# Kernel optimization log

Measured on AMD Instinct MI355X. Metric: run time of the kernel, lower is better.

The kernel has to match this reference:

```python
import math
import jax
import jax.numpy as jnp
from jax import lax

D_MODEL = 1024
BATCH = 16
SEQ = 256
DEPTH = 2
DEC_BATCH = 2
DEC_SEQ = 1024
PAST_LEN = 256

GRID_W = 64
N_EVEN = (DEPTH + 1) // 2
N_ODD = DEPTH // 2

ATTN_HEADS = 8
ATTN_KV_HEADS = 2
HEAD_DIM = 64
ROPE_THETA = 10000.0
Q_BLOCK = 128
ATTN_Q_DIM = ATTN_HEADS * HEAD_DIM
ATTN_KV_DIM = ATTN_KV_HEADS * HEAD_DIM

SSD_HEADS = 8
SSD_HEAD_DIM = 64
SSD_D_INNER = SSD_HEADS * SSD_HEAD_DIM
SSD_GROUPS = 2
SSD_STATE = 64
SSD_CONV_K = 5
SSD_CHUNK = 128
SSD_CONV_DIM = SSD_D_INNER + 2 * SSD_GROUPS * SSD_STATE

AB_IN_DIM = ATTN_Q_DIM + 2 * ATTN_KV_DIM + SSD_D_INNER + SSD_CONV_DIM + 2 * SSD_HEADS
AB_SPLITS = (ATTN_Q_DIM, ATTN_Q_DIM + ATTN_KV_DIM, ATTN_Q_DIM + 2 * ATTN_KV_DIM,
             ATTN_Q_DIM + 2 * ATTN_KV_DIM + SSD_D_INNER,
             ATTN_Q_DIM + 2 * ATTN_KV_DIM + SSD_D_INNER + SSD_CONV_DIM)
AB_MIX_DIM = ATTN_Q_DIM + SSD_D_INNER

RWKV_HEAD_DIM = 64
RWKV_HEADS = D_MODEL // RWKV_HEAD_DIM
R_DECAY = 64
R_AAA = 64
R_GATE = 128

FFN_DIM = (((8 * D_MODEL + 2) // 3 + 255) // 256) * 256

RMS_EPS = 1e-6
GN_EPS = 64e-5
L2_EPS = 1e-12
F32 = jnp.float32


def rmsnorm(x, g, eps=RMS_EPS):
    xf = x.astype(F32)
    y = xf * lax.rsqrt(jnp.mean(xf * xf, axis=-1, keepdims=True) + eps)
    return (y * g.astype(F32)).astype(x.dtype)


def ada_params(cvec, w, b):
    m = jnp.einsum('...d,de->...e', jax.nn.silu(cvec), w) + b
    return jnp.split(m[..., None, :], 6, axis=-1)


def modulate(h, shift, scale):
    return h * (1 + scale) + shift


def swiglu(h, w_gate, w_up, w_down):
    hid = jax.nn.silu(jnp.einsum('btd,df->btf', h, w_gate)) * jnp.einsum('btd,df->btf', h, w_up)
    return jnp.einsum('btf,fd->btd', hid, w_down)


def grid_rope(n_tokens):
    rows = n_tokens // GRID_W
    row = jnp.repeat(jnp.arange(rows, dtype=F32), GRID_W)
    col = jnp.tile(jnp.arange(GRID_W, dtype=F32), rows)
    n_freq = HEAD_DIM // 4
    inv_freq = ROPE_THETA ** (-jnp.arange(n_freq, dtype=F32) / n_freq)
    ang = jnp.concatenate([row[:, None] * inv_freq, col[:, None] * inv_freq], axis=-1)
    return jnp.cos(ang), jnp.sin(ang)


def apply_rope(x, cos, sin):
    xf = x.astype(F32)
    x1, x2 = jnp.split(xf, 2, axis=-1)
    c = cos[None, :, None, :]
    s = sin[None, :, None, :]
    return jnp.concatenate([x1 * c - x2 * s, x1 * s + x2 * c], axis=-1).astype(x.dtype)


def block_attention(q, k, v):
    b, n, nh, d = q.shape
    kvh = k.shape[2]
    grp = nh // kvh
    nb = n // Q_BLOCK
    qb = jnp.moveaxis(q.reshape(b, nb, Q_BLOCK, kvh, grp, d), 1, 0)
    scale = d ** -0.5

    def one_block(qblk):
        s = jnp.einsum('bqkgd,bskd->bkgqs', qblk, k).astype(F32) * scale
        p = jax.nn.softmax(s, axis=-1).astype(v.dtype)
        return jnp.einsum('bkgqs,bskd->bqkgd', p, v)

    o = lax.map(one_block, qb)
    return jnp.moveaxis(o, 0, 1).reshape(b, n, nh * d)


def centred_dwconv(x, w, b):
    pad = SSD_CONV_K // 2
    n = x.shape[1]
    xp = jnp.pad(x, ((0, 0), (pad, pad), (0, 0)))
    y = b
    for i in range(SSD_CONV_K):
        y = y + xp[:, i:i + n] * w[i]
    return y


def ssd_chunked(x, dt, A, bm, cm, h0):
    b, n, nh, hp = x.shape
    ng, ns = bm.shape[2], bm.shape[3]
    L = SSD_CHUNK
    nc = n // L
    bh = jnp.repeat(bm.astype(F32), nh // ng, axis=2).reshape(b, nc, L, nh, ns)
    ch = jnp.repeat(cm.astype(F32), nh // ng, axis=2).reshape(b, nc, L, nh, ns)
    xdt = (x.astype(F32) * dt[..., None]).reshape(b, nc, L, nh, hp)
    a_cs = jnp.cumsum((dt * A).reshape(b, nc, L, nh), axis=2)
    lower = jnp.tril(jnp.ones((L, L), dtype=bool))[None, None, :, :, None]
    seg = jnp.exp(jnp.where(lower, a_cs[:, :, :, None, :] - a_cs[:, :, None, :, :], -jnp.inf))
    scores = jnp.einsum('bclhn,bcshn->bclsh', ch, bh) * seg
    y_diag = jnp.einsum('bclsh,bcshp->bclhp', scores, xdt)
    decay_end = jnp.exp(a_cs[:, :, -1:, :] - a_cs)
    chunk_states = jnp.einsum('bclhn,bclhp->bchpn', bh * decay_end[..., None], xdt)
    chunk_decay = jnp.exp(a_cs[:, :, -1, :])

    def carry_step(h, inp):
        st, dec = inp
        return h * dec[:, :, None, None] + st, h

    h_final, h_in = lax.scan(carry_step, h0.astype(F32),
                             (jnp.moveaxis(chunk_states, 1, 0), jnp.moveaxis(chunk_decay, 1, 0)))
    h_in = jnp.moveaxis(h_in, 0, 1)
    y_off = jnp.einsum('bclhn,bchpn->bclhp', ch * jnp.exp(a_cs)[..., None], h_in)
    return (y_diag + y_off).reshape(b, n, nh, hp), h_final


def mixer_ab(h, w_in, w_out, q_g, k_g, conv_w, conv_b, dt_bias, a_log, d_skip, ssd_g,
             rope, ctx_k, ctx_v, h0_f, h0_b):
    b, n, _ = h.shape
    proj = jnp.einsum('btd,de->bte', h, w_in)
    q, k, v, z, xbc, dt = jnp.split(proj, AB_SPLITS, axis=-1)
    q = rmsnorm(q.reshape(b, n, ATTN_HEADS, HEAD_DIM), q_g)
    k = rmsnorm(k.reshape(b, n, ATTN_KV_HEADS, HEAD_DIM), k_g)
    v = v.reshape(b, n, ATTN_KV_HEADS, HEAD_DIM)
    if rope is not None:
        q = apply_rope(q, rope[0], rope[1])
        k = apply_rope(k, rope[0], rope[1])
    if ctx_k is None:
        keys, vals = k, v
    else:
        keys = jnp.concatenate([ctx_k.astype(k.dtype), k], axis=1)
        vals = jnp.concatenate([ctx_v.astype(v.dtype), v], axis=1)
    attn = block_attention(q, keys, vals)
    xbc = jax.nn.silu(centred_dwconv(xbc, conv_w, conv_b))
    xs, bm, cm = jnp.split(xbc, [SSD_D_INNER, SSD_D_INNER + SSD_GROUPS * SSD_STATE], axis=-1)
    xs = xs.reshape(b, n, SSD_HEADS, SSD_HEAD_DIM)
    bm = bm.reshape(b, n, SSD_GROUPS, SSD_STATE)
    cm = cm.reshape(b, n, SSD_GROUPS, SSD_STATE)
    dt = jax.nn.softplus(dt.astype(F32).reshape(b, n, 2, SSD_HEADS) + dt_bias.astype(F32))
    A = -jnp.exp(a_log.astype(F32))
    y_f, hf = ssd_chunked(xs, dt[:, :, 0], A[0], bm, cm, h0_f)
    y_b, hb = ssd_chunked(xs[:, ::-1], dt[:, ::-1, 1], A[1], bm[:, ::-1], cm[:, ::-1], h0_b)
    y = y_f + y_b[:, ::-1] + d_skip.astype(F32)[:, None] * xs.astype(F32)
    y = rmsnorm(y.reshape(b, n, SSD_D_INNER) * jax.nn.silu(z.astype(F32)), ssd_g).astype(h.dtype)
    out = jnp.einsum('bte,ed->btd', jnp.concatenate([attn.astype(h.dtype), y], axis=-1), w_out)
    return out, k, v, hf, hb


def centred_shift(x):
    prev = jnp.pad(x, ((0, 0), (1, 0), (0, 0)))[:, :-1]
    nxt = jnp.pad(x, ((0, 0), (0, 1), (0, 0)))[:, 1:]
    return prev - x, nxt - x


def split_heads(t):
    return t.reshape(t.shape[:-1] + (RWKV_HEADS, RWKV_HEAD_DIM))


def rwkv7_scan(r, w, k, v, kk, a, s0):
    def step(S, inp):
        r_t, w_t, k_t, v_t, kk_t, a_t = inp
        sa = jnp.einsum('bhvk,bhk->bhv', S, kk_t)
        S = (S * w_t[:, :, None, :] - sa[..., None] * (kk_t * a_t)[:, :, None, :]
             + v_t[..., None] * k_t[:, :, None, :])
        return S, jnp.einsum('bhvk,bhk->bhv', S, r_t)

    xs = tuple(jnp.moveaxis(t, 1, 0) for t in (r, w, k, v, kk, a))
    s_final, y = lax.scan(step, s0.astype(F32), xs)
    return jnp.moveaxis(y, 0, 1), s_final


def mixer_rwkv(h, mu, w_r, w_k, w_v, w0, w1, w2, a0, a1, a2, g1, g2, k_k, k_a, r_k, ln_g, ln_b, w_o,
               s0_f, s0_b):
    b, n, _ = h.shape
    dp, dn = centred_shift(h)
    xmix = h[:, :, None, :] + dp[:, :, None, :] * mu[0] + dn[:, :, None, :] * mu[1]
    xr, xw, xk, xv, xa, xg = (xmix[:, :, i] for i in range(6))
    r = jnp.einsum('btd,de->bte', xr, w_r).astype(F32)
    k = jnp.einsum('btd,de->bte', xk, w_k).astype(F32)
    v = jnp.einsum('btd,de->bte', xv, w_v).astype(F32)
    wl = w0[:, None, None, :] + jnp.einsum('jbtr,jrd->jbtd', jnp.tanh(jnp.einsum('btd,jdr->jbtr', xw, w1)), w2)
    decay = jnp.exp(-jnp.exp(-jax.nn.softplus(-wl.astype(F32)) - 0.5))
    a = jax.nn.sigmoid((a0[:, None, None, :]
                        + jnp.einsum('jbtr,jrd->jbtd', jnp.einsum('btd,jdr->jbtr', xa, a1), a2)).astype(F32))
    g = jnp.einsum('btr,rd->btd', jax.nn.sigmoid(jnp.einsum('btd,dr->btr', xg, g1)), g2).astype(F32)
    kk = split_heads(k * k_k.astype(F32))
    kk = kk * lax.rsqrt(jnp.sum(kk * kk, axis=-1, keepdims=True) + L2_EPS)
    k_dir = split_heads(k[None] * (1 + (a - 1) * k_a.astype(F32)))
    rh, vh, a_h, w_h = split_heads(r), split_heads(v), split_heads(a), split_heads(decay)
    y_f, s_f = rwkv7_scan(rh, w_h[0], k_dir[0], vh, kk, a_h[0], s0_f)
    y_b, s_b = rwkv7_scan(rh[:, ::-1], w_h[1][:, ::-1], k_dir[1][:, ::-1], vh[:, ::-1], kk[:, ::-1],
                          a_h[1][:, ::-1], s0_b)
    y = y_f + y_b[:, ::-1]
    mean = jnp.mean(y, axis=-1, keepdims=True)
    var = jnp.mean(jnp.square(y - mean), axis=-1, keepdims=True)
# ... rest of the reference not shown
```

## Files before the change

kernel.hip:

```cpp
#include <hip/hip_runtime.h>
#include <cstdio>
#include <cstdint>

#ifndef MK_N_LAUNCHES
#define MK_N_LAUNCHES 1
#endif

#define LAS __attribute__((address_space(3)))
#define GAS __attribute__((address_space(1)))
typedef _Float16 h16;
typedef _Float16 h16x2 __attribute__((ext_vector_type(2)));
typedef _Float16 h16x4 __attribute__((ext_vector_type(4)));
typedef _Float16 h16x8 __attribute__((ext_vector_type(8)));
typedef float f32x4 __attribute__((ext_vector_type(4)));
typedef float f32x2 __attribute__((ext_vector_type(2)));
typedef unsigned u32x4 __attribute__((ext_vector_type(4)));

constexpr int D = 1024, NTOK = 6144, NCTX = 4096, FF = 2816;
constexpr int PROJ_LD = 2176;
constexpr int NPH = 21;
constexpr int NWAVES = 8, NTHREADS = 512;

constexpr size_t MiB = 1u << 20;
constexpr size_t WS_CTL = 0, CTL_ZERO_BYTES = 32768;
// ... 127 lines not shown
        const unsigned gen = old / nloc;
        if (old + 1u == (gen + 1u) * nloc) {
            __builtin_amdgcn_fence(__ATOMIC_RELEASE, "agent");
            asm volatile("s_waitcnt vmcnt(0)" ::: "memory");
            const unsigned og = xb_add(&bar[XB_TOP], 1u);
            const unsigned tg = og / nx;
            if (og + 1u == (tg + 1u) * nx) xb_add(&bar[XB_TOPGEN], 1u);
            else XB_SPIN(xb_ld(&bar[XB_TOPGEN]) == tg, bar);
            __builtin_amdgcn_fence(__ATOMIC_ACQUIRE, "agent");
            xb_add(&bar[XB_XGEN(b.x)], 1u);
            asm volatile("s_waitcnt vmcnt(0)" ::: "memory");
        } else {
            XB_SPIN(xb_ld(&bar[XB_XGEN(b.x)]) == gen, bar);
            __builtin_amdgcn_fence(__ATOMIC_ACQUIRE, "agent");
            asm volatile("s_waitcnt vmcnt(0)" ::: "memory");
        }
    }
    __syncthreads();
}

struct GemmTile { const h16* A; int lda; const h16* Bt; int ldb; int K; int m0, n0; };
constexpr int GEMM_STAGE_BYTES = 49152;

template <int BM>
__device__ __forceinline__ void gemm_tile(const Ctx& c, const GemmTile& g, f32x4 (&acc)[BM / 64][4]) {
    constexpr int MF = BM / 64, WM = BM / 4;
    LAS unsigned char* lds = c.lds;
    const int tid = c.tid, lane = c.lane, wave = c.wave;
    const int wm = wave >> 1, wn = wave & 1;
    const int srow = tid >> 3, schunk = (tid & 7) ^ (srow & 7);
    const h16* gA = g.A + (size_t)(g.m0 + srow) * g.lda + schunk * 8;
    const h16* gB = g.Bt + (size_t)(g.n0 + srow) * g.ldb + schunk * 8;
    const size_t stepA = (size_t)64 * g.lda, stepB = (size_t)64 * g.ldb;
    const unsigned ldsw = (unsigned)wave * 1024u;
    const int fr = lane & 15, fq = lane >> 4;
    int offA[2], offB[2];
#pragma unroll
    for (int s = 0; s < 2; ++s) {
        offA[s] = (wm * WM + fr) * 128 + (((s * 4 + fq) ^ (fr & 7)) << 4);
        offB[s] = 32768 + (wn * 64 + fr) * 128 + (((s * 4 + fq) ^ (fr & 7)) << 4);
    }
#pragma unroll
    for (int i = 0; i < MF; ++i)
#pragma unroll
        for (int j = 0; j < 4; ++j) acc[i][j] = (f32x4){0.f, 0.f, 0.f, 0.f};
    const int nk = g.K >> 6;
#define GEMM_STAGE(kt, buf) do { \
        _Pragma("unroll") for (int _p = 0; _p < MF; ++_p) \
            __builtin_amdgcn_global_load_lds((const unsigned*)(gA + _p * stepA + (size_t)(kt) * 64), (LAS unsigned*)(lds + (buf) * GEMM_STAGE_BYTES + _p * 8192 + ldsw), 16, 0, 0); \
        _Pragma("unroll") for (int _p = 0; _p < 2; ++_p) \
            __builtin_amdgcn_global_load_lds((const unsigned*)(gB + _p * stepB + (size_t)(kt) * 64), (LAS unsigned*)(lds + (buf) * GEMM_STAGE_BYTES + 32768 + _p * 8192 + ldsw), 16, 0, 0); \
    } while (0)
    GEMM_STAGE(0, 0);
    if (nk > 1) GEMM_STAGE(1, 1);
    int cur = 0;
    for (int kt = 0; kt < nk; ++kt) {
        if (kt + 1 < nk) { if (MF == 4) asm volatile("s_waitcnt vmcnt(6)" ::: "memory"); else asm volatile("s_waitcnt vmcnt(5)" ::: "memory"); }
        else asm volatile("s_waitcnt vmcnt(0)" ::: "memory");
        asm volatile("s_waitcnt lgkmcnt(0)" ::: "memory");
        __builtin_amdgcn_s_barrier();
        asm volatile("" ::: "memory");
        if (kt + 2 < nk) { const int nb = cur >= 1 ? cur - 1 : 2; GEMM_STAGE(kt + 2, nb); }
        const LAS unsigned char* lb = lds + cur * GEMM_STAGE_BYTES;
#pragma unroll
        for (int s = 0; s < 2; ++s) {
            h16x8 af[MF], bf[4];
#pragma unroll
            for (int i = 0; i < MF; ++i) af[i] = *(const LAS h16x8*)(lb + offA[s] + i * 2048);
#pragma unroll
            for (int j = 0; j < 4; ++j) bf[j] = *(const LAS h16x8*)(lb + offB[s] + j * 2048);
#pragma unroll
            for (int i = 0; i < MF; ++i)
#pragma unroll
                for (int j = 0; j < 4; ++j) acc[i][j] = __builtin_amdgcn_mfma_f32_16x16x32_f16(bf[j], af[i], acc[i][j], 0, 0, 0);
        }
        cur = cur == 2 ? 0 : cur + 1;
    }
    asm volatile("s_waitcnt lgkmcnt(0)" ::: "memory");
    __builtin_amdgcn_s_barrier();
    asm volatile("" ::: "memory");
#undef GEMM_STAGE
}

__device__ __forceinline__ void tr_item(const float* W, int ldw, int nvalid, int k0, int n0, h16* dst, int ldd, int drow0, LAS float* scr, int lane) {
    const int c4 = lane & 7, kr = lane >> 3;
    const bool ok = (n0 + 4 * c4) < nvalid;
#pragma unroll
    for (int i = 0; i < 8; ++i) {
        const int kk = kr + 8 * i;
        const f32x4 v = ok ? *(const f32x4*)(W + (size_t)(k0 + kk) * ldw + n0 + 4 * c4) : (f32x4){0.f, 0.f, 0.f, 0.f};
        LAS float* s = scr + kk * 33 + 4 * c4;
        s[0] = v[0]; s[1] = v[1]; s[2] = v[2]; s[3] = v[3];
    }
    asm volatile("s_waitcnt lgkmcnt(0)" ::: "memory");
    const int cch = lane & 7;
#pragma unroll
    for (int j = 0; j < 4; ++j) {
        const int n = (lane >> 3) + 8 * j; const LAS float* s = scr + (8 * cch) * 33 + n;
        h16x8 o;
#pragma unroll
        for (int e = 0; e < 8; ++e) o[e] = (h16)s[e * 33];
        *(h16x8*)(dst + (size_t)(drow0 + n) * ldd + k0 + 8 * cch) = o;
    }
    asm volatile("s_waitcnt lgkmcnt(0)" ::: "memory");
}
struct TrJob { const float* src; int K, N, ldw, nvalid; h16* dst; int ldd, kind, base; };
__device__ __forceinline__ int tr_job(const Params& p, int j, TrJob& J) {
    unsigned char* ws = p.ws;
    switch (j) {
    case 0: J = {p.in[I_WIN], 1024, 2176, 2064, 2064, (h16*)(ws + WS_WIN), 1024, 0, 0}; break;
    case 1: J = {p.in[I_WOUT], 1024, 1024, 1024, 1024, (h16*)(ws + WS_WOUT), 1024, 0, 0}; break;
    case 2: case 3: J = {p.in[I_WG] + (size_t)(j - 2) * 1024 * 2816, 1024, 2816, 2816, 2816, (h16*)(ws + WS_WGU) + (size_t)(j - 2) * 5632 * 1024, 1024, 1, 0}; break;
    case 4: case 5: J = {p.in[I_WU] + (size_t)(j - 4) * 1024 * 2816, 1024, 2816, 2816, 2816, (h16*)(ws + WS_WGU) + (size_t)(j - 4) * 5632 * 1024, 1024, 2, 0}; break;
    case 6: case 7: J = {p.in[I_WD] + (size_t)(j - 6) * 2816 * 1024, 2816, 1024, 1024, 1024, (h16*)(ws + WS_WDN) + (size_t)(j - 6) * 1024 * 2816, 2816, 0, 0}; break;
    case 8: J = {p.in[I_WR], 1024, 1024, 1024, 1024, (h16*)(ws + WS_WRKV), 1024, 0, 0}; break;
    case 9: J = {p.in[I_WK], 1024, 1024, 1024, 1024, (h16*)(ws + WS_WRKV), 1024, 0, 1024}; break;
    case 10: J = {p.in[I_WV], 1024, 1024, 1024, 1024, (h16*)(ws + WS_WRKV), 1024, 0, 2048}; break;
    case 11: case 12: J = {p.in[I_W1] + (size_t)(j - 11) * 1024 * 64, 1024, 64, 64, 64, (h16*)(ws + WS_WRKV), 1024, 0, 3072 + 64 * (j - 11)}; break;
    case 13: case 14: J = {p.in[I_A1] + (size_t)(j - 13) * 1024 * 64, 1024, 64, 64, 64, (h16*)(ws + WS_WRKV), 1024, 0, 3072 + 128 + 64 * (j - 13)}; break;
    case 15: J = {p.in[I_G1], 1024, 128, 128, 128, (h16*)(ws + WS_WRKV), 1024, 0, 3072 + 256}; break;
    case 16: J = {p.in[I_WO], 1024, 1024, 1024, 1024, (h16*)(ws + WS_WO), 1024, 0, 0}; break;
    case 17: case 18: J = {p.in[I_W2] + (size_t)(j - 17) * 64 * 1024, 64, 1024, 1024, 1024, (h16*)(ws + WS_W2T) + (size_t)(j - 17) * 1024 * 64, 64, 0, 0}; break;
    case 19: case 20: J = {p.in[I_A2] + (size_t)(j - 19) * 64 * 1024, 64, 1024, 1024, 1024, (h16*)(ws + WS_A2T) + (size_t)(j - 19) * 1024 * 64, 64, 0, 0}; break;
    default: J = {p.in[I_G2], 128, 1024, 1024, 1024, (h16*)(ws + WS_G2T), 128, 0, 0}; break;
    }
    return (J.K / 64) * (J.N / 32);
}
constexpr int N_TRJOBS = 22;

__device__ __forceinline__ void ada_unit(const Params& p, const Ctx& c, int u) {
    LAS float* sc = (LAS float*)c.lds;
    LAS float* red = (LAS float*)(c.lds + 16384);
    const int layer = u / 96, cb = u % 96;
    __syncthreads();
    for (int i = c.tid; i < 3072; i += NTHREADS) {
        const int k = i >> 10, d = i & 1023;
        const float v = (k == 0) ? p.in[I_CCTX][d] : p.in[I_C][(k - 1) * 1024 + d];
        sc[i] = silu_f(v);
    }
    __syncthreads();
    const int tx = c.tid & 15, dg = c.tid >> 4;
    const float* w = p.in[I_MODW] + (size_t)layer * 1024 * 6144 + (size_t)(dg * 32) * 6144 + cb * 64 + tx * 4;
    f32x4 a0 = {0, 0, 0, 0}, a1 = a0, a2 = a0;
#pragma unroll 8
    for (int d = 0; d < 32; ++d) {
        const f32x4 wv = *(const f32x4*)(w + (size_t)d * 6144);
        const int dd = dg * 32 + d;
        a0 += wv * sc[dd]; a1 += wv * sc[1024 + dd]; a2 += wv * sc[2048 + dd];
    }
    *(LAS f32x4*)(red + (dg * 3 + 0) * 64 + tx * 4) = a0;
    *(LAS f32x4*)(red + (dg * 3 + 1) * 64 + tx * 4) = a1;
    *(LAS f32x4*)(red + (dg * 3 + 2) * 64 + tx * 4) = a2;
    __syncthreads();
    if (c.tid < 192) {
        const int k = c.tid >> 6, col = c.tid & 63;
        float s = p.in[I_MODB][layer * 6144 + cb * 64 + col];
#pragma unroll 8
        for (int g = 0; g < 32; ++g) s += red[(g * 3 + k) * 64 + col];
        ((float*)(p.ws + WS_ADA))[(layer * 3 + k) * 6144 + cb * 64 + col] = s;
    }
}

constexpr int N_CONV_ITEMS = 11392, N_CONV_UNITS = N_CONV_ITEMS / 64;
__device__ __forceinline__ void conv_unit(const Params& p, const Ctx& c, int u) {
    LAS float* scr = (LAS float*)(c.lds + c.wave * 16384);
    __syncthreads();
// ... 155 lines not shown
        const int r2 = lat ? row - NCTX : row;
        const int t = lat ? (r2 & 1023) : (r2 & 255), T = lat ? 1024 : 256;
        const float* a = ada + (size_t)(3 + stream_of(row)) * 6144;
        f32x4 h0[4], hp[4], hn[4];
        load_row(X + (size_t)row * D, lane, h0);
        const float r0 = row_rstd(h0);
        const bool hasp = t > 0, hasn = t < T - 1;
        float rp = 0.f, rn = 0.f;
        if (hasp) { load_row(X + (size_t)(row - 1) * D, lane, hp); rp = row_rstd(hp); }
        if (hasn) { load_row(X + (size_t)(row + 1) * D, lane, hn); rn = row_rstd(hn); }
#pragma unroll
        for (int j = 0; j < 4; ++j) {
            const int col = 256 * j + 4 * lane;
            const f32x4 gg = *(const f32x4*)(g + col), sh = *(const f32x4*)(a + col), sc = *(const f32x4*)(a + 1024 + col);
            const f32x4 m = gg * (sc + 1.f);
            const f32x4 hh = h0[j] * r0 * m + sh;
            f32x4 dp = -hh, dn = -hh;
            if (hasp) dp = (hp[j] * rp * m + sh) - hh;
            if (hasn) dn = (hn[j] * rn * m + sh) - hh;
#pragma unroll
            for (int i = 0; i < 6; ++i) {
                const f32x4 m0 = *(const f32x4*)(p.in[I_MU] + i * 1024 + col), m1 = *(const f32x4*)(p.in[I_MU] + (6 + i) * 1024 + col);
                *(h16x4*)(xm + ((size_t)i * NTOK + row) * D + col) = cvt4(hh + dp * m0 + dn * m1);
            }
        }
    }
}

template <int N> __device__ __forceinline__ float dpp_row_shr1(float x) {
    return __builtin_bit_cast(float, __builtin_amdgcn_update_dpp(0x3f800000, __builtin_bit_cast(int, x), 0x110 + N, 0xf, 0xf, false));
}
__device__ __forceinline__ float dpp_bcast15(float x) {
    return __builtin_bit_cast(float, __builtin_amdgcn_update_dpp(0, __builtin_bit_cast(int, x), 0x150 + 15, 0xf, 0xf, false));
}
template <int J> struct TriSolve {
    static __device__ __forceinline__ void run(float (&Tm)[4], const float (&nL)[16]) {
#pragma unroll
        for (int cc = 0; cc < 4; ++cc) { float src_ = Tm[cc]; fmac_bc_safe<J>(Tm[cc], src_, nL[J]); }
        if constexpr (J < 14) TriSolve<J + 1>::run(Tm, nL);
    }
};
__device__ __forceinline__ void phase_rwkvprep(const Params& p, const Ctx& c) {
    const int gw = c.bid * NWAVES + c.wave, NGW = c.G * NWAVES, lane = c.lane;
    const int i = lane & 15, g = lane >> 4;
    LAS unsigned char* scr = c.lds + c.wave * 8192;
    const h16* r16 = (const h16*)(p.ws + WS_R16); const h16* k16 = (const h16*)(p.ws + WS_K16);
    float* bonus = (float*)(p.ws + WS_BONUS);
    for (int item = gw; item < 2 * 384 * 16; item += NGW) {
        const int h = item & 15, rbg = (item >> 4) % 384, dir = item / (16 * 384);
        const int row0 = rbg * 16, row = row0 + (dir ? 15 - i : i);
        h16* dec = (h16*)(p.ws + WS_DEC16) + (size_t)dir * NTOK * D; h16* a16 = (h16*)(p.ws + WS_A16) + (size_t)dir * NTOK * D;
        float kv[16], rv[16], wv[16], av[16];
#pragma unroll
        for (int q = 0; q < 4; ++q) {
            const size_t o = (size_t)row * D + h * 64 + 16 * q + 4 * g;
            const h16x4 k4 = *(const h16x4*)(k16 + o), r4 = *(const h16x4*)(r16 + o), d4 = *(const h16x4*)(dec + o), a4 = *(const h16x4*)(a16 + o);
#pragma unroll
            for (int jj = 0; jj < 4; ++jj) { kv[4 * q + jj] = (float)k4[jj]; rv[4 * q + jj] = (float)r4[jj]; wv[4 * q + jj] = 1.f - (float)d4[jj]; av[4 * q + jj] = (float)a4[jj]; }
        }
        float kap[16], ss = 0.f;
#pragma unroll
        for (int q = 0; q < 4; ++q) {
            const f32x4 kkw = *(const f32x4*)(p.in[I_KKW] + h * 64 + 16 * q + 4 * g);
#pragma unroll
            for (int jj = 0; jj < 4; ++jj) { kap[4 * q + jj] = kv[4 * q + jj] * kkw[jj]; ss += kap[4 * q + jj] * kap[4 * q + jj]; }
        }
        ss = rowsum4(ss);
        const float rn = rsqrtf(ss + 1e-12f);
        float bon = 0.f;
        float beta[16], kt[16];
#pragma unroll
        for (int q = 0; q < 4; ++q) {
            const f32x4 ka4 = *(const f32x4*)(p.in[I_KA] + h * 64 + 16 * q + 4 * g), rk4 = *(const f32x4*)(p.in[I_RK] + h * 64 + 16 * q + 4 * g);
#pragma unroll
            for (int jj = 0; jj < 4; ++jj) {
                const int m = 4 * q + jj;
                kap[m] *= rn; beta[m] = kap[m] * av[m]; kt[m] = kv[m] * (1.f + (av[m] - 1.f) * ka4[jj]);
                bon += rv[m] * kt[m] * rk4[jj];
            }
        }
        bon = rowsum4(bon);
        if (g == 0) bonus[((size_t)dir * NTOK + row) * 16 + h] = bon;
        f32x4 A1 = {0.f, 0.f, 0.f, 0.f}, Lm = A1, N1 = A1, N2 = A1;
        h16 kapo[16], rho[16], kbo[16], bbo[16];
        float gcv[16];
#pragma unroll
        for (int m = 0; m < 16; ++m) {
            float G = wv[m];
            G *= dpp_row_shr1<1>(G); G *= dpp_row_shr1<2>(G); G *= dpp_row_shr1<4>(G); G *= dpp_row_shr1<8>(G);
            const float Gex = dpp_row_shr1<1>(G), GC = dpp_bcast15(G), rG = 1.f / G;
            const float kh = kap[m] * Gex, rh = rv[m] * G, k_h = kt[m] * rG, b_h = beta[m] * rG;
            A1 = __builtin_amdgcn_mfma_f32_16x16x4f32(k_h, kh, A1, 0, 0, 0);
            Lm = __builtin_amdgcn_mfma_f32_16x16x4f32(b_h, kh, Lm, 0, 0, 0);
            N1 = __builtin_amdgcn_mfma_f32_16x16x4f32(k_h, rh, N1, 0, 0, 0);
            N2 = __builtin_amdgcn_mfma_f32_16x16x4f32(b_h, rh, N2, 0, 0, 0);
            kapo[m] = (h16)kh; rho[m] = (h16)rh; kbo[m] = (h16)(k_h * GC); bbo[m] = (h16)(b_h * GC); gcv[m] = GC;
        }
#pragma unroll
        for (int r = 0; r < 4; ++r) { const int j = 4 * g + r; if (!(j < i)) { A1[r] = 0.f; Lm[r] = 0.f; } if (!(j <= i)) { N1[r] = 0.f; N2[r] = 0.f; } }
        LAS float* Lb = (LAS float*)(scr + 4096);
        *(LAS f32x4*)(Lb + i * 16 + 4 * g) = Lm;
        LAS h16* kbT = (LAS h16*)scr;
#pragma unroll
        for (int m = 0; m < 16; ++m) {
            const int f = m >> 2, kc = 4 * g + (m & 3);
            const int u = ((f * 16 + kc) * 4 + (i >> 2)) * 8 + (i & 3);
            kbT[u] = kbo[m]; kbT[u + 4] = bbo[m];
        }
        asm volatile("s_waitcnt lgkmcnt(0)" ::: "memory");
        float nL[16];
#pragma unroll
        for (int q = 0; q < 4; ++q) { const f32x4 v = *(const LAS f32x4*)(Lb + i * 16 + 4 * q); nL[4 * q] = -v[0]; nL[4 * q + 1] = -v[1]; nL[4 * q + 2] = -v[2]; nL[4 * q + 3] = -v[3]; }
        float Tm[4];
#pragma unroll
        for (int cc = 0; cc < 4; ++cc) Tm[cc] = (i == 4 * g + cc) ? 1.f : 0.f;
        asm volatile("s_nop 1" : "+v"(Tm[0]), "+v"(Tm[1]), "+v"(Tm[2]), "+v"(Tm[3]));
        TriSolve<0>::run(Tm, nL);
        unsigned char* item_o = p.ws + WS_OPS2 + (size_t)item * OPS2_ITEM;
        {
            h16x8 o;
#pragma unroll
            for (int s = 0; s < 2; ++s) {
#pragma unroll
                for (int e = 0; e < 8; ++e) o[e] = kapo[8 * s + e];
                *(h16x8*)(dec + (size_t)(row0 + i) * D + h * 64 + (g * 2 + s) * 8) = o;
#pragma unroll
                for (int e = 0; e < 8; ++e) o[e] = rho[8 * s + e];
                *(h16x8*)(a16 + (size_t)(row0 + i) * D + h * 64 + (g * 2 + s) * 8) = o;
            }
        }
#pragma unroll
        for (int q = 0; q < 4; ++q) *(u32x4*)(item_o + (q * 64 + lane) * 16) = *(const LAS u32x4*)(scr + (q * 64 + lane) * 16);
        *(h16x4*)(item_o + 4096 + (i * 4 + g) * 8) = cvt4(A1);
        { f32x4 t4 = {Tm[0], Tm[1], Tm[2], Tm[3]}; *(h16x4*)(item_o + 4608 + (i * 4 + g) * 8) = cvt4(t4); }
        { h16x8 o; for (int r = 0; r < 4; ++r) { o[r] = (h16)N1[r]; o[4 + r] = (h16)N2[r]; } *(h16x8*)(item_o + 5120 + (i * 4 + g) * 16) = o; }
        if (i == 0) {
#pragma unroll
            for (int q = 0; q < 4; ++q) *(f32x4*)(item_o + 6144 + (16 * q + 4 * g) * 4) = (f32x4){gcv[4 * q], gcv[4 * q + 1], gcv[4 * q + 2], gcv[4 * q + 3]};
        }
        asm volatile("s_waitcnt lgkmcnt(0)" ::: "memory");
    }
}

__device__ __forceinline__ void phase_rwkvpost(const Params& p, const Ctx& c) {
    const int gw = c.bid * NWAVES + c.wave, NGW = c.G * NWAVES, lane = c.lane;
    const h16* y16 = (const h16*)(p.ws + WS_Y16); const h16* v16 = (const h16*)(p.ws + WS_V16); const h16* g16 = (const h16*)(p.ws + WS_G16);
    const float* bonus = (const float*)(p.ws + WS_BONUS);
    h16* hA = (h16*)(p.ws + WS_HA);
    for (int row = gw; row < NTOK; row += NGW) {
        const int c0 = lane * 16;
        float y[16]; float s = 0.f;
#pragma unroll
        for (int e = 0; e < 2; ++e) {
            const h16x8 a = *(const h16x8*)(y16 + (size_t)row * D + c0 + 8 * e), b = *(const h16x8*)(y16 + ((size_t)NTOK + row) * D + c0 + 8 * e);
#pragma unroll
            for (int q = 0; q < 8; ++q) { y[8 * e + q] = (float)a[q] + (float)b[q]; s += y[8 * e + q]; }
        }
        s += __shfl_xor(s, 1); s += __shfl_xor(s, 2);
        const float mean = s * (1.f / 64.f);
        float vs = 0.f;
#pragma unroll
        for (int e = 0; e < 16; ++e) { y[e] -= mean; vs += y[e] * y[e]; }
        vs += __shfl_xor(vs, 1); vs += __shfl_xor(vs, 2);
        const float rstd = rsqrtf(vs * (1.f / 64.f) + 64e-5f);
        const float bon = bonus[row * 16 + (lane >> 2)] + bonus[((size_t)NTOK + row) * 16 + (lane >> 2)];
#pragma unroll
        for (int e = 0; e < 2; ++e) {
            const h16x8 vv = *(const h16x8*)(v16 + (size_t)row * D + c0 + 8 * e), gv = *(const h16x8*)(g16 + (size_t)row * D + c0 + 8 * e);
            h16x8 o;
#pragma unroll
            for (int q = 0; q < 8; ++q) {
                const int cc = c0 + 8 * e + q;
                const float yn = y[8 * e + q] * rstd * p.in[I_LNG][cc] + p.in[I_LNB][cc];
                o[q] = (h16)((yn + bon * (float)vv[q]) * (float)gv[q]);
            }
            *(h16x8*)(hA + (size_t)row * D + c0 + 8 * e) = o;
        }
    }
}
// ... 401 lines not shown
        for (int i = 0; i < 4; ++i) {
            const int row = g.m0 + wm * 64 + 16 * i + fr;
            const bool lat = row >= NCTX;
            const int r2 = lat ? row - NCTX : row;
            const int b = lat ? (r2 >> 10) : (r2 >> 8), t = lat ? (r2 & 1023) : (r2 & 255);
            if (pn < 5) {
                float ss = 0.f;
#pragma unroll
                for (int j = 0; j < 4; ++j) ss += acc[i][j][0] * acc[i][j][0] + acc[i][j][1] * acc[i][j][1] + acc[i][j][2] * acc[i][j][2] + acc[i][j][3] * acc[i][j][3];
                ss = rowsum4(ss);
                const float rstd = rsqrtf(ss * (1.f / 64.f) + 1e-6f);
                const float* gw_ = (pn < 4) ? p.in[I_QG] : p.in[I_KG];
                f32x4 xn[4];
#pragma unroll
                for (int j = 0; j < 4; ++j) xn[j] = acc[i][j] * rstd * *(const f32x4*)(gw_ + 16 * j + 4 * fq);
                if (lat) {
#pragma unroll
                    for (int j = 0; j < 2; ++j) {
                        const f32x4 cs = *(const f32x4*)(rc + t * 32 + 16 * j + 4 * fq), sn = *(const f32x4*)(rs + t * 32 + 16 * j + 4 * fq);
                        const f32x4 x1 = xn[j], x2 = xn[j + 2];
                        xn[j] = x1 * cs - x2 * sn; xn[j + 2] = x1 * sn + x2 * cs;
                    }
                }
                if (pn < 4) {
                    h16* q16 = (h16*)(p.ws + WS_Q16) + (size_t)row * 512 + (2 * pn + wn) * 64 + 4 * fq;
#pragma unroll
                    for (int j = 0; j < 4; ++j) *(h16x4*)(q16 + 16 * j) = cvt4(xn[j] * 0.125f);
                } else {
                    h16* kd = lat ? (h16*)(p.ws + WS_K16L) + ((size_t)(b * 2 + wn) * 1280 + 256 + t) * 64 + 4 * fq
                                  : (h16*)(p.ws + WS_K16C) + ((size_t)(b * 2 + wn) * 256 + t) * 64 + 4 * fq;
#pragma unroll
                    for (int j = 0; j < 4; ++j) {
                        *(h16x4*)(kd + 16 * j) = cvt4(xn[j]);
                        if (!lat) *(f32x4*)(p.out + O_K + (size_t)row * 128 + wn * 64 + 16 * j + 4 * fq) = xn[j];
                    }
                }
            } else {
                h16* vt = lat ? (h16*)(p.ws + WS_VT16L) + (size_t)(b * 2 + wn) * 64 * 1280 + 256 + t
                              : (h16*)(p.ws + WS_VT16C) + (size_t)(b * 2 + wn) * 64 * 256 + t;
                const int ld = lat ? 1280 : 256;
#pragma unroll
                for (int j = 0; j < 4; ++j) {
#pragma unroll
                    for (int r = 0; r < 4; ++r) vt[(size_t)(16 * j + 4 * fq + r) * ld] = (h16)acc[i][j][r];
                    if (!lat) *(f32x4*)(p.out + O_V + (size_t)row * 128 + wn * 64 + 16 * j + 4 * fq) = acc[i][j];
                }
            }
        }
    }
}
__device__ __forceinline__ void phase_gemm_res(const Params& p, const Ctx& c, const h16* A, int lda, const h16* Bt, int K, int layer, int gate_chunk, bool init, bool dry, bool ffn_pre) {
    float* X = (float*)(p.ws + WS_X);
    float* Xw = dry ? (float*)(p.ws + WS_PROJ) : X;
    const int fr = c.lane & 15, fq = c.lane >> 4, wm = c.wave >> 1, wn = c.wave & 1;
    for (int u = c.bid; u < 32 * 8; u += c.G) {
        const int pm = u & 31, pn = u >> 5;
        GemmTile g{A, lda, Bt, K, K, pm * 192, pn * 128};
        f32x4 acc[3][4]; gemm_tile<192>(c, g, acc);
#pragma unroll
        for (int i = 0; i < 3; ++i) {
            const int row = g.m0 + wm * 48 + 16 * i + fr;
            const float* gt = ada_chunk(p, layer, row, gate_chunk);
            const float* base = init ? xin_row(p, row) : X + (size_t)row * D;
            float ss = 0.f;
            const float* scp = ada_chunk(p, layer, row, 4);
#pragma unroll
            for (int j = 0; j < 4; ++j) {
                const int col = g.n0 + wn * 64 + 16 * j + 4 * fq;
                const f32x4 xn = *(const f32x4*)(base + col) + *(const f32x4*)(gt + col) * acc[i][j];
                *(f32x4*)(Xw + (size_t)row * D + col) = xn;
                if (ffn_pre) {
                    ss += xn[0] * xn[0] + xn[1] * xn[1] + xn[2] * xn[2] + xn[3] * xn[3];
                    const f32x4 pre = xn * *(const f32x4*)(p.in[I_NFG] + layer * 1024 + col) * (*(const f32x4*)(scp + col) + 1.f);
                    *(h16x4*)((h16*)(p.ws + (layer ? WS_XMIX : WS_HA)) + (size_t)row * D + col) = cvt4(pre);
                }
            }
            if (ffn_pre) { ss = rowsum4(ss); if (fq == 0 && !dry) atomicAdd((float*)(p.ws + WS_ROWSS) + layer * NTOK + row, ss); }
        }
    }
}
__device__ __forceinline__ void phase_gemm_gu(const Params& p, const Ctx& c, int layer) {
    h16* hid = (h16*)(p.ws + WS_HID);
    const int fr = c.lane & 15, fq = c.lane >> 4, wm = c.wave >> 1, wn = c.wave & 1;
    for (int u = c.bid; u < 24 * 44; u += c.G) {
        const int pm = u % 24, pn = u / 24;
        GemmTile g{(const h16*)(p.ws + (layer ? WS_XMIX : WS_HA)), D, (const h16*)(p.ws + WS_WGU) + (size_t)layer * 5632 * 1024, D, D, pm * 256, pn * 128};
        f32x4 acc[4][4]; gemm_tile<256>(c, g, acc);
        const int hc0 = (g.n0 + wn * 64) / 2 + 4 * fq, nb0 = g.n0 + wn * 64 + 4 * fq;
#pragma unroll
        for (int i = 0; i < 4; ++i) {
            const int row = g.m0 + wm * 64 + 16 * i + fr;
            const float rstd = rsqrtf(((const float*)(p.ws + WS_ROWSS))[layer * NTOK + row] * (1.f / 1024.f) + 1e-6f);
            const float* fb = (const float*)(p.ws + WS_FBIAS) + (size_t)(layer * 3 + stream_of(row)) * 5632 + nb0;
#pragma unroll
            for (int j = 0; j < 2; ++j) {
                const f32x4 bg = *(const f32x4*)(fb + 16 * j), bu = *(const f32x4*)(fb + 16 * (j + 2));
                f32x4 o;
#pragma unroll
                for (int r = 0; r < 4; ++r) o[r] = silu_f(acc[i][j][r] * rstd + bg[r]) * (acc[i][j + 2][r] * rstd + bu[r]);
                *(h16x4*)(hid + (size_t)row * FF + hc0 + 16 * j) = cvt4(o);
            }
        }
    }
}
__device__ __forceinline__ void phase_gemm_rkv(const Params& p, const Ctx& c) {
    h16* lora = (h16*)(p.ws + WS_LORA16);
    const h16* xm = (const h16*)(p.ws + WS_XMIX);
    const int fr = c.lane & 15, fq = c.lane >> 4, wm = c.wave >> 1, wn = c.wave & 1;
    for (int u = c.bid; u < 24 * 27; u += c.G) {
        const int pm = u % 24, pn = u / 24;
        const int ai = pn < 8 ? 0 : pn < 16 ? 2 : pn < 24 ? 3 : pn == 24 ? 1 : pn == 25 ? 4 : 5;
        GemmTile g{xm + (size_t)ai * NTOK * D, D, (const h16*)(p.ws + WS_WRKV), D, D, pm * 256, pn * 128};
        f32x4 acc[4][4]; gemm_tile<256>(c, g, acc);
#pragma unroll
        for (int i = 0; i < 4; ++i) {
            const int row = g.m0 + wm * 64 + 16 * i + fr;
#pragma unroll
            for (int j = 0; j < 4; ++j) {
                const int col = g.n0 + wn * 64 + 16 * j + 4 * fq;
                f32x4 v = acc[i][j];
                if (pn < 24) *(h16x4*)((h16*)(p.ws + (pn < 8 ? WS_R16 : pn < 16 ? WS_K16 : WS_V16)) + (size_t)row * D + (col & 1023)) = cvt4(v);
                else {
                    if (pn == 24) { for (int r = 0; r < 4; ++r) v[r] = 2.f * sigmoid_f(2.f * v[r]) - 1.f; }
                    else if (pn == 26) { for (int r = 0; r < 4; ++r) v[r] = sigmoid_f(v[r]); }
                    *(h16x4*)(lora + (size_t)row * 384 + col - 3072) = cvt4(v);
                }
            }
        }
    }
}
__device__ __forceinline__ void phase_gemm_lora2(const Params& p, const Ctx& c) {
    const h16* lora = (const h16*)(p.ws + WS_LORA16);
    h16* dec16 = (h16*)(p.ws + WS_DEC16); h16* a16 = (h16*)(p.ws + WS_A16); h16* g16 = (h16*)(p.ws + WS_G16);
    const int fr = c.lane & 15, fq = c.lane >> 4, wm = c.wave >> 1, wn = c.wave & 1;
    for (int u = c.bid; u < 24 * 40; u += c.G) {
        const int pm = u % 24, pn = u / 24, gq = pn >> 3, n0 = (pn & 7) * 128;
        const int K = gq < 4 ? 64 : 128;
        const h16* A = lora + (gq < 2 ? 64 * gq : gq < 4 ? 128 + 64 * (gq - 2) : 256);
        const h16* Bt = gq < 2 ? (const h16*)(p.ws + WS_W2T) + (size_t)gq * 65536 : gq < 4 ? (const h16*)(p.ws + WS_A2T) + (size_t)(gq - 2) * 65536 : (const h16*)(p.ws + WS_G2T);
        GemmTile g{A, 384, Bt, K, K, pm * 256, n0};
        f32x4 acc[4][4]; gemm_tile<256>(c, g, acc);
#pragma unroll
        for (int i = 0; i < 4; ++i) {
            const int row = g.m0 + wm * 64 + 16 * i + fr;
#pragma unroll
            for (int j = 0; j < 4; ++j) {
                const int col = n0 + wn * 64 + 16 * j + 4 * fq;
                f32x4 v = acc[i][j];
                if (gq < 2) {
                    const f32x4 w0 = *(const f32x4*)(p.in[I_W0] + gq * 1024 + col);
                    for (int r = 0; r < 4; ++r) { const float wl = w0[r] + v[r]; const float uu = 0.60653066f * sigmoid_f(wl); v[r] = 1.f - __expf(-uu); }
                    *(h16x4*)(dec16 + ((size_t)gq * NTOK + row) * D + col) = cvt4(v);
                } else if (gq < 4) {
                    const f32x4 a0 = *(const f32x4*)(p.in[I_A0] + (gq - 2) * 1024 + col);
                    for (int r = 0; r < 4; ++r) v[r] = sigmoid_f(a0[r] + v[r]);
                    *(h16x4*)(a16 + ((size_t)(gq - 2) * NTOK + row) * D + col) = cvt4(v);
                } else *(h16x4*)(g16 + (size_t)row * D + col) = cvt4(v);
            }
        }
    }
}

#ifdef ONLY_PHASE
#define PH_ON(k) ((k) == ONLY_PHASE)
#else
#define PH_ON(k) true
#endif
#ifndef REP_MASK
#define REP_MASK 0u
#endif
#define NREP(k) (((REP_MASK >> (k)) & 1u) ? 2 : 1)
#define PHASE(k, call) do { if (PH_ON(k) && lo <= (k) && (k) < hi) { _Pragma("unroll") for (int rep = NREP(k) - 1; rep >= 0; --rep) { const bool dry = rep > 0; (void)dry; call; if ((k) + 1 < hi || dry) xcd_barrier(bar); } } } while (0)

__global__ void __launch_bounds__(NTHREADS, 2) mk_fwd(Params p) {
    extern __shared__ __attribute__((aligned(16))) unsigned char lds_raw[];
    Ctx c;
    c.lds = (LAS unsigned char*)lds_raw;
    c.tid = threadIdx.x; c.lane = c.tid & 63; c.wave = __builtin_amdgcn_readfirstlane(c.tid >> 6);
    c.bid = blockIdx.x; c.G = gridDim.x;
    volatile LAS unsigned* misc = (volatile LAS unsigned*)(c.lds + LDS_MISC);
    if (c.tid < 64) misc[c.tid] = 0u;
    __syncthreads();
    const int lo = p.ph_lo, hi = p.ph_hi;
// ... 48 lines not shown
```

Baseline: 1.040 ms.

## Use wider 192x256 GEMM tiles for gate/up FFN and fp16 MFMA in RWKV chunk

```diff
diff --git a/kernel.hip b/kernel.hip
--- a/kernel.hip
+++ b/kernel.hip
@@ -233,6 +233,62 @@
 #undef GEMM_STAGE
 }
 
+constexpr int GEMMW_STAGE = 57344;
+__device__ __forceinline__ void gemm_tile_wide(const Ctx& c, const GemmTile& g, f32x4 (&acc)[3][8]) {
+    LAS unsigned char* lds = c.lds;
+    const int tid = c.tid, lane = c.lane, wave = c.wave;
+    const int wm = wave >> 1, wn = wave & 1;
+    const int srow = tid >> 3, schunk = (tid & 7) ^ (srow & 7);
+    const h16* gA = g.A + (size_t)(g.m0 + srow) * g.lda + schunk * 8;
+    const h16* gB = g.Bt + (size_t)(g.n0 + srow) * g.ldb + schunk * 8;
+    const size_t stepA = (size_t)64 * g.lda, stepB = (size_t)64 * g.ldb;
+    const unsigned ldsw = (unsigned)wave * 1024u;
+    const int fr = lane & 15, fq = lane >> 4;
+    int offA[2], offB[2];
+#pragma unroll
+    for (int s = 0; s < 2; ++s) {
+        offA[s] = (wm * 48 + fr) * 128 + (((s * 4 + fq) ^ (fr & 7)) << 4);
+        offB[s] = 24576 + (wn * 128 + fr) * 128 + (((s * 4 + fq) ^ (fr & 7)) << 4);
+    }
+#pragma unroll
+    for (int i = 0; i < 3; ++i)
+#pragma unroll
+        for (int j = 0; j < 8; ++j) acc[i][j] = (f32x4){0.f, 0.f, 0.f, 0.f};
+    const int nk = g.K >> 6;
+#define GW_STAGE(kt, buf) do { \
+        _Pragma("unroll") for (int _p = 0; _p < 3; ++_p) \
+            __builtin_amdgcn_global_load_lds((const unsigned*)(gA + _p * stepA + (size_t)(kt) * 64), (LAS unsigned*)(lds + (buf) * GEMMW_STAGE + _p * 8192 + ldsw), 16, 0, 0); \
+        _Pragma("unroll") for (int _p = 0; _p < 4; ++_p) \
+            __builtin_amdgcn_global_load_lds((const unsigned*)(gB + _p * stepB + (size_t)(kt) * 64), (LAS unsigned*)(lds + (buf) * GEMMW_STAGE + 24576 + _p * 8192 + ldsw), 16, 0, 0); \
+    } while (0)
+    GW_STAGE(0, 0);
+    for (int kt = 0; kt < nk; ++kt) {
+        asm volatile("s_waitcnt vmcnt(0)" ::: "memory");
+        asm volatile("s_waitcnt lgkmcnt(0)" ::: "memory");
+        __builtin_amdgcn_s_barrier();
+        asm volatile("" ::: "memory");
+        const int cur = kt & 1;
+        if (kt + 1 < nk) GW_STAGE(kt + 1, cur ^ 1);
+        const LAS unsigned char* lb = lds + cur * GEMMW_STAGE;
+#pragma unroll
+        for (int s = 0; s < 2; ++s) {
+            h16x8 af[3], bf[8];
+#pragma unroll
+            for (int i = 0; i < 3; ++i) af[i] = *(const LAS h16x8*)(lb + offA[s] + i * 2048);
+#pragma unroll
+            for (int j = 0; j < 8; ++j) bf[j] = *(const LAS h16x8*)(lb + offB[s] + j * 2048);
+#pragma unroll
+            for (int i = 0; i < 3; ++i)
+#pragma unroll
+                for (int j = 0; j < 8; ++j) acc[i][j] = __builtin_amdgcn_mfma_f32_16x16x32_f16(bf[j], af[i], acc[i][j], 0, 0, 0);
+        }
+    }
+    asm volatile("s_waitcnt lgkmcnt(0)" ::: "memory");
+    __builtin_amdgcn_s_barrier();
+    asm volatile("" ::: "memory");
+#undef GW_STAGE
+}
+
 __device__ __forceinline__ void tr_item(const float* W, int ldw, int nvalid, int k0, int n0, h16* dst, int ldd, int drow0, LAS float* scr, int lane) {
     const int c4 = lane & 7, kr = lane >> 3;
     const bool ok = (n0 + 4 * c4) < nvalid;
@@ -554,19 +610,26 @@
         bon = rowsum4(bon);
         if (g == 0) bonus[((size_t)dir * NTOK + row) * 16 + h] = bon;
         f32x4 A1 = {0.f, 0.f, 0.f, 0.f}, Lm = A1, N1 = A1, N2 = A1;
-        h16 kapo[16], rho[16], kbo[16], bbo[16];
+        h16 kapo[16], rho[16], kbo[16], bbo[16], kho[16], bho[16];
         float gcv[16];
 #pragma unroll
         for (int m = 0; m < 16; ++m) {
             float G = wv[m];
             G *= dpp_row_shr1<1>(G); G *= dpp_row_shr1<2>(G); G *= dpp_row_shr1<4>(G); G *= dpp_row_shr1<8>(G);
-            const float Gex = dpp_row_shr1<1>(G), GC = dpp_bcast15(G), rG = 1.f / G;
+            const float Gex = dpp_row_shr1<1>(G), GC = dpp_bcast15(G), rG = __builtin_amdgcn_rcpf(G);
             const float kh = kap[m] * Gex, rh = rv[m] * G, k_h = kt[m] * rG, b_h = beta[m] * rG;
-            A1 = __builtin_amdgcn_mfma_f32_16x16x4f32(k_h, kh, A1, 0, 0, 0);
-            Lm = __builtin_amdgcn_mfma_f32_16x16x4f32(b_h, kh, Lm, 0, 0, 0);
-            N1 = __builtin_amdgcn_mfma_f32_16x16x4f32(k_h, rh, N1, 0, 0, 0);
-            N2 = __builtin_amdgcn_mfma_f32_16x16x4f32(b_h, rh, N2, 0, 0, 0);
             kapo[m] = (h16)kh; rho[m] = (h16)rh; kbo[m] = (h16)(k_h * GC); bbo[m] = (h16)(b_h * GC); gcv[m] = GC;
+            kho[m] = (h16)fminf(fmaxf(k_h, -60000.f), 60000.f); bho[m] = (h16)fminf(fmaxf(b_h, -60000.f), 60000.f);
+        }
+#pragma unroll
+        for (int s = 0; s < 2; ++s) {
+            h16x8 ka8, rh8, kh8, bh8;
+#pragma unroll
+            for (int e = 0; e < 8; ++e) { ka8[e] = kapo[8 * s + e]; rh8[e] = rho[8 * s + e]; kh8[e] = kho[8 * s + e]; bh8[e] = bho[8 * s + e]; }
+            A1 = __builtin_amdgcn_mfma_f32_16x16x32_f16(kh8, ka8, A1, 0, 0, 0);
+            Lm = __builtin_amdgcn_mfma_f32_16x16x32_f16(bh8, ka8, Lm, 0, 0, 0);
+            N1 = __builtin_amdgcn_mfma_f32_16x16x32_f16(kh8, rh8, N1, 0, 0, 0);
+            N2 = __builtin_amdgcn_mfma_f32_16x16x32_f16(bh8, rh8, N2, 0, 0, 0);
         }
 #pragma unroll
         for (int r = 0; r < 4; ++r) { const int j = 4 * g + r; if (!(j < i)) { A1[r] = 0.f; Lm[r] = 0.f; } if (!(j <= i)) { N1[r] = 0.f; N2[r] = 0.f; } }
@@ -1134,23 +1197,26 @@
 __device__ __forceinline__ void phase_gemm_gu(const Params& p, const Ctx& c, int layer) {
     h16* hid = (h16*)(p.ws + WS_HID);
     const int fr = c.lane & 15, fq = c.lane >> 4, wm = c.wave >> 1, wn = c.wave & 1;
-    for (int u = c.bid; u < 24 * 44; u += c.G) {
-        const int pm = u % 24, pn = u / 24;
-        GemmTile g{(const h16*)(p.ws + (layer ? WS_XMIX : WS_HA)), D, (const h16*)(p.ws + WS_WGU) + (size_t)layer * 5632 * 1024, D, D, pm * 256, pn * 128};
-        f32x4 acc[4][4]; gemm_tile<256>(c, g, acc);
-        const int hc0 = (g.n0 + wn * 64) / 2 + 4 * fq, nb0 = g.n0 + wn * 64 + 4 * fq;
-#pragma unroll
-        for (int i = 0; i < 4; ++i) {
-            const int row = g.m0 + wm * 64 + 16 * i + fr;
+    for (int u = c.bid; u < 32 * 22; u += c.G) {
+        const int pm = u & 31, pn = u >> 5;
+        GemmTile g{(const h16*)(p.ws + (layer ? WS_XMIX : WS_HA)), D, (const h16*)(p.ws + WS_WGU) + (size_t)layer * 5632 * 1024, D, D, pm * 192, pn * 256};
+        f32x4 acc[3][8]; gemm_tile_wide(c, g, acc);
+#pragma unroll
+        for (int i = 0; i < 3; ++i) {
+            const int row = g.m0 + wm * 48 + 16 * i + fr;
             const float rstd = rsqrtf(((const float*)(p.ws + WS_ROWSS))[layer * NTOK + row] * (1.f / 1024.f) + 1e-6f);
-            const float* fb = (const float*)(p.ws + WS_FBIAS) + (size_t)(layer * 3 + stream_of(row)) * 5632 + nb0;
-#pragma unroll
-            for (int j = 0; j < 2; ++j) {
-                const f32x4 bg = *(const f32x4*)(fb + 16 * j), bu = *(const f32x4*)(fb + 16 * (j + 2));
-                f32x4 o;
-#pragma unroll
-                for (int r = 0; r < 4; ++r) o[r] = silu_f(acc[i][j][r] * rstd + bg[r]) * (acc[i][j + 2][r] * rstd + bu[r]);
-                *(h16x4*)(hid + (size_t)row * FF + hc0 + 16 * j) = cvt4(o);
+#pragma unroll
+            for (int cc = 0; cc < 2; ++cc) {
+                const int nb0 = g.n0 + wn * 128 + 64 * cc + 4 * fq, hc0 = (g.n0 + wn * 128 + 64 * cc) / 2 + 4 * fq;
+                const float* fb = (const float*)(p.ws + WS_FBIAS) + (size_t)(layer * 3 + stream_of(row)) * 5632 + nb0;
+#pragma unroll
+                for (int j = 0; j < 2; ++j) {
+                    const f32x4 bg = *(const f32x4*)(fb + 16 * j), bu = *(const f32x4*)(fb + 16 * (j + 2));
+                    f32x4 o;
+#pragma unroll
+                    for (int r = 0; r < 4; ++r) o[r] = silu_f(acc[i][4 * cc + j][r] * rstd + bg[r]) * (acc[i][4 * cc + j + 2][r] * rstd + bu[r]);
+                    *(h16x4*)(hid + (size_t)row * FF + hc0 + 16 * j) = cvt4(o);
+                }
             }
         }
     }
```

New measurement: 998.7 us. -4.0%, faster.
